# Performance work log

Measured on AMD Instinct MI355X. Metric: run time of the kernel, lower is better.

Reference implementation:

```python
"""One inference step of a hybrid chunk-causal streaming encoder trunk (DEPTH layers).

Each layer is a single mixer sub-layer with parallel head groups (Hymba style):
  h = RMSNorm_pre(x) * (1 + scale(c)) + shift(c)          (adaLN modulation)
  one combined input projection h @ w_in -> columns partitioned into
     stick-breaking group : q, k, v (8 heads x 64) and a SiLU gate (512)
     MLA group            : c_q (384), c_kv (256), shared rotary key (32), SiLU gate (512)
  stick-breaking attention (strictly per-frame causal, no positional encoding)
  multi-head latent attention (block-causal chunk mask, CHUNK = 64, decoupled rotary key)
  branch outputs * SiLU(gate), concatenated -> one output projection w_out
  y = x + gate(c) * RMSNorm_post(out)                   (sandwich norm, adaLN gate)

Inputs:
  x_prompt (BATCH, SEQ, D_MODEL), x_sample (DEC_BATCH, DEC_SEQ, D_MODEL)
  cache_sb_k, cache_sb_v   (DEPTH, DEC_BATCH, PAST_LEN, SB_HEADS, SB_HEAD_DIM)
  cache_mla_ckv            (DEPTH, DEC_BATCH, PAST_LEN, KV_LORA_RANK)   normalised latent
  cache_mla_krope          (DEPTH, DEC_BATCH, PAST_LEN, MLA_ROPE_DIM)   rotated shared key
  c_prompt (BATCH, D_MODEL), c_sample (DEC_BATCH, D_MODEL)
  weights, each with a leading DEPTH axis.
Output tuple:
  (y_prompt (BATCH, SEQ, D_MODEL),
   y_sample (DEC_BATCH, DEC_SEQ, D_MODEL),
   new_sb_k_prompt   (DEPTH, BATCH, SEQ, SB_HEADS, SB_HEAD_DIM),
   new_sb_v_prompt   (DEPTH, BATCH, SEQ, SB_HEADS, SB_HEAD_DIM),
   new_ckv_prompt    (DEPTH, BATCH, SEQ, KV_LORA_RANK),
   new_krope_prompt  (DEPTH, BATCH, SEQ, MLA_ROPE_DIM),
   new_sb_k_sample   (DEPTH, DEC_BATCH, DEC_SEQ, SB_HEADS, SB_HEAD_DIM),
   new_sb_v_sample   (DEPTH, DEC_BATCH, DEC_SEQ, SB_HEADS, SB_HEAD_DIM),
   new_ckv_sample    (DEPTH, DEC_BATCH, DEC_SEQ, KV_LORA_RANK),
   new_krope_sample  (DEPTH, DEC_BATCH, DEC_SEQ, MLA_ROPE_DIM))
"""
import jax, jax.numpy as jnp
from jax import lax

D_MODEL = 1024
BATCH = 32
SEQ = 2048
DEPTH = 1
DEC_BATCH = 16
DEC_SEQ = 64
PAST_LEN = 4096

CHUNK = 64
Q_BLOCK = 128
D_MIX = D_MODEL
SB_WIDTH = D_MIX // 2
MLA_WIDTH = D_MIX - SB_WIDTH
SB_HEAD_DIM = 64
SB_HEADS = SB_WIDTH // SB_HEAD_DIM
MLA_V_DIM = 64
MLA_HEADS = MLA_WIDTH // MLA_V_DIM
MLA_NOPE_DIM = 64
MLA_ROPE_DIM = 32
Q_LORA_RANK = 3 * D_MODEL // 8
KV_LORA_RANK = D_MODEL // 4
ROPE_THETA = 10000.0
EPS = 1e-6
IN_SIZES = (SB_WIDTH, SB_WIDTH, SB_WIDTH, SB_WIDTH,
            Q_LORA_RANK, KV_LORA_RANK, MLA_ROPE_DIM, MLA_WIDTH)
IN_COLS = SB_WIDTH * 4 + Q_LORA_RANK + KV_LORA_RANK + MLA_ROPE_DIM + MLA_WIDTH


def rms_norm(x, g):
    xf = x.astype(jnp.float32)
    y = xf * lax.rsqrt(jnp.mean(xf * xf, axis=-1, keepdims=True) + EPS)
    return (y * g.astype(jnp.float32)).astype(x.dtype)


def rope(x, pos):
    r = x.shape[-1]
    inv_freq = ROPE_THETA ** (-jnp.arange(0, r, 2, dtype=jnp.float32) / r)
    ang = pos.astype(jnp.float32)[:, None] * inv_freq[None, :]
    cos = jnp.cos(ang)[:, None, :]
    sin = jnp.sin(ang)[:, None, :]
    xf = x.astype(jnp.float32)
    x1, x2 = xf[..., : r // 2], xf[..., r // 2:]
    return jnp.concatenate([x1 * cos - x2 * sin, x2 * cos + x1 * sin], axis=-1).astype(x.dtype)


def split_cols(a, sizes):
    out, start = [], 0
    for s in sizes:
        out.append(a[..., start:start + s])
        start += s
    return out


def stick_breaking_block(q, k, v, q_pos, k_pos):
    z = jnp.einsum('bqhd,bkhd->bhqk', q, k).astype(jnp.float32) * (SB_HEAD_DIM ** -0.5)
    causal = k_pos[None, :] < q_pos[:, None]
    log_beta = jax.nn.log_sigmoid(z)
    log_rem = jnp.where(causal, log_beta - z, 0.0)
    tail = lax.cumsum(log_rem, axis=3, reverse=True) - log_rem
    w = jnp.where(causal, jnp.exp(log_beta + tail), 0.0)
    return jnp.einsum('bhqk,bkhd->bqhd', w.astype(v.dtype), v)


def mla_block(q_nope, q_rope, k_nope, k_rope, v, q_pos, k_pos):
    s = (jnp.einsum('bqhn,bkhn->bhqk', q_nope, k_nope)
         + jnp.einsum('bqhr,bkr->bhqk', q_rope, k_rope)).astype(jnp.float32)
    s = s * ((MLA_NOPE_DIM + MLA_ROPE_DIM) ** -0.5)
    visible = (k_pos[None, :] // CHUNK) <= (q_pos[:, None] // CHUNK)
    s = jnp.where(visible, s, jnp.finfo(jnp.float32).min)
    p = jax.nn.softmax(s, axis=-1)
    return jnp.einsum('bhqk,bkhv->bqhv', p.astype(v.dtype), v)


def sweep_query_blocks(fn, qs, kvs, q_pos, k_pos):
    b, t = qs[0].shape[0], qs[0].shape[1]
    if t <= Q_BLOCK:
        return fn(*qs, *kvs, q_pos, k_pos)
    n = t // Q_BLOCK
    qs_b = tuple(jnp.moveaxis(a.reshape(b, n, Q_BLOCK, *a.shape[2:]), 1, 0) for a in qs)

    def one(args):
        blk, pos = args
        return fn(*blk, *kvs, pos, k_pos)

    out = lax.map(one, (qs_b, q_pos.reshape(n, Q_BLOCK)))
    return jnp.moveaxis(out, 0, 1).reshape(b, t, *out.shape[3:])


def mixer_layer(x, c, pos, past_sb_k, past_sb_v, past_ckv, past_krope,
                ada_w, ada_b, pre_g, w_in, q_norm_g, w_uq, kv_norm_g, w_ukv, w_out, post_g):
    b, t, _ = x.shape
    mod = jax.nn.silu(c) @ ada_w + ada_b
    shift, scale, gate = jnp.split(mod[:, None, :], 3, axis=-1)
    h = rms_norm(x, pre_g) * (1.0 + scale) + shift
    proj = h @ w_in
    sb_q, sb_k, sb_v, sb_g, c_q, c_kv, k_rope, mla_g = split_cols(proj, IN_SIZES)
    sb_q = sb_q.reshape(b, t, SB_HEADS, SB_HEAD_DIM)
    sb_k = sb_k.reshape(b, t, SB_HEADS, SB_HEAD_DIM)
    sb_v = sb_v.reshape(b, t, SB_HEADS, SB_HEAD_DIM)
    q = (rms_norm(c_q, q_norm_g) @ w_uq).reshape(b, t, MLA_HEADS, MLA_NOPE_DIM + MLA_ROPE_DIM)
    q_nope = q[..., :MLA_NOPE_DIM]
    q_rope = rope(q[..., MLA_NOPE_DIM:], pos)
    c_kv = rms_norm(c_kv, kv_norm_g)
    k_rope = rope(k_rope[:, :, None, :], pos)[:, :, 0, :]
    if past_sb_k is None:
        all_sb_k, all_sb_v, all_ckv, all_krope, k_pos = sb_k, sb_v, c_kv, k_rope, pos
    else:
        past_len = past_sb_k.shape[1]
        all_sb_k = jnp.concatenate([past_sb_k, sb_k], axis=1)
        all_sb_v = jnp.concatenate([past_sb_v, sb_v], axis=1)
        all_ckv = jnp.concatenate([past_ckv, c_kv], axis=1)
        all_krope = jnp.concatenate([past_krope, k_rope], axis=1)
        k_pos = jnp.concatenate([jnp.arange(past_len, dtype=jnp.int32), pos])
    tk = all_ckv.shape[1]
    kv = (all_ckv @ w_ukv).reshape(b, tk, MLA_HEADS, MLA_NOPE_DIM + MLA_V_DIM)
    k_nope, mla_v = kv[..., :MLA_NOPE_DIM], kv[..., MLA_NOPE_DIM:]
    sb_o = sweep_query_blocks(stick_breaking_block, (sb_q,), (all_sb_k, all_sb_v), pos, k_pos)
    mla_o = sweep_query_blocks(mla_block, (q_nope, q_rope), (k_nope, all_krope, mla_v), pos, k_pos)
    mixed = jnp.concatenate([sb_o.reshape(b, t, SB_WIDTH) * jax.nn.silu(sb_g),
                             mla_o.reshape(b, t, MLA_WIDTH) * jax.nn.silu(mla_g)], axis=-1)
    y = x + gate * rms_norm(mixed @ w_out, post_g)
    return y, sb_k, sb_v, c_kv, k_rope


def setup_inputs(seed: int = 0) -> dict:
    key = jax.random.key(seed)
    ks = jax.random.split(key, 20)
    f32 = jnp.float32
    nrm = lambda k, shape, s=1.0: (jax.random.normal(k, shape, f32) * s)
    return {
        "x_prompt": nrm(ks[0], (BATCH, SEQ, D_MODEL)),
        "x_sample": nrm(ks[1], (DEC_BATCH, DEC_SEQ, D_MODEL)),
        "cache_sb_k": nrm(ks[2], (DEPTH, DEC_BATCH, PAST_LEN, SB_HEADS, SB_HEAD_DIM)),
        "cache_sb_v": nrm(ks[3], (DEPTH, DEC_BATCH, PAST_LEN, SB_HEADS, SB_HEAD_DIM)),
        "cache_mla_ckv": nrm(ks[4], (DEPTH, DEC_BATCH, PAST_LEN, KV_LORA_RANK)),
        "cache_mla_krope": nrm(ks[5], (DEPTH, DEC_BATCH, PAST_LEN, MLA_ROPE_DIM)),
        "c_prompt": nrm(ks[6], (BATCH, D_MODEL)),
        "c_sample": nrm(ks[7], (DEC_BATCH, D_MODEL)),
        "ada_w": nrm(ks[8], (DEPTH, D_MODEL, 3 * D_MODEL), D_MODEL ** -0.5),
        "ada_b": nrm(ks[9], (DEPTH, 3 * D_MODEL), 0.01),
        "pre_norm_g": 1.0 + nrm(ks[10], (DEPTH, D_MODEL), 0.01),
        "w_in": nrm(ks[11], (DEPTH, D_MODEL, IN_COLS), D_MODEL ** -0.5),
        "q_norm_g": 1.0 + nrm(ks[12], (DEPTH, Q_LORA_RANK), 0.01),
        "w_uq": nrm(ks[13], (DEPTH, Q_LORA_RANK, MLA_HEADS * (MLA_NOPE_DIM + MLA_ROPE_DIM)), Q_LORA_RANK ** -0.5),
        "kv_norm_g": 1.0 + nrm(ks[14], (DEPTH, KV_LORA_RANK), 0.01),
        "w_ukv": nrm(ks[15], (DEPTH, KV_LORA_RANK, MLA_HEADS * (MLA_NOPE_DIM + MLA_V_DIM)), KV_LORA_RANK ** -0.5),
        "w_out": nrm(ks[16], (DEPTH, D_MIX, D_MODEL), D_MIX ** -0.5),
        "post_norm_g": 1.0 + nrm(ks[17], (DEPTH, D_MODEL), 0.01),
    }


def reference(x_prompt, x_sample, cache_sb_k, cache_sb_v, cache_mla_ckv, cache_mla_krope,
              c_prompt, c_sample, ada_w, ada_b, pre_norm_g, w_in, q_norm_g, w_uq,
              kv_norm_g, w_ukv, w_out, post_norm_g):
    pos_p = jnp.arange(x_prompt.shape[1], dtype=jnp.int32)
    pos_s = cache_sb_k.shape[2] + jnp.arange(x_sample.shape[1], dtype=jnp.int32)
    yp, ys = x_prompt, x_sample
    sk_p, sv_p, ckv_p, kr_p = [], [], [], []
    sk_s, sv_s, ckv_s, kr_s = [], [], [], []
    for l in range(DEPTH):
        w = (ada_w[l], ada_b[l], pre_norm_g[l], w_in[l], q_norm_g[l], w_uq[l],
             kv_norm_g[l], w_ukv[l], w_out[l], post_norm_g[l])
        yp, a, b_, c_, d_ = mixer_layer(yp, c_prompt, pos_p, None, None, None, None, *w)
        sk_p.append(a); sv_p.append(b_); ckv_p.append(c_); kr_p.append(d_)
        ys, a, b_, c_, d_ = mixer_layer(ys, c_sample, pos_s, cache_sb_k[l], cache_sb_v[l],
                                        cache_mla_ckv[l], cache_mla_krope[l], *w)
        sk_s.append(a); sv_s.append(b_); ckv_s.append(c_); kr_s.append(d_)
    return (yp, ys,
            jnp.stack(sk_p), jnp.stack(sv_p), jnp.stack(ckv_p), jnp.stack(kr_p),
            jnp.stack(sk_s), jnp.stack(sv_s), jnp.stack(ckv_s), jnp.stack(kr_s))
```

## Files before the change

### kernel.hip

```cpp
#include <hip/hip_runtime.h>
#include <hip/hip_cooperative_groups.h>
#include <cstdio>
namespace cg = cooperative_groups;

#define DI __device__ __forceinline__
typedef unsigned short u16;
typedef short bf16x8 __attribute__((ext_vector_type(8)));
typedef short s16x4 __attribute__((ext_vector_type(4)));
typedef float f32x4 __attribute__((ext_vector_type(4)));
typedef float f32x16 __attribute__((ext_vector_type(16)));
typedef unsigned u32x4 __attribute__((ext_vector_type(4)));
typedef unsigned u32x2 __attribute__((ext_vector_type(2)));

constexpr int T_P = 2048, T_S = 64, PAST = 4096;
constexpr int NTOK_P = 65536, NTOK = 66560;
constexpr int TKS = PAST + T_S;
constexpr int NKV = NTOK_P + 16 * TKS;
constexpr int IN_COLS = 3232, NPAD = 3328;
constexpr float EPS = 1e-6f;
constexpr float LOG2E = 1.4426950408889634f;
constexpr float QS_SB = 0.125f * LOG2E;
constexpr float QS_MLA = 0.10206207261596575f * LOG2E;
constexpr float SB_DONE = 7.5e-37f;

constexpr size_t O_YP = 0, O_YS = 67108864, O_SKP = 68157440, O_SVP = 101711872, O_CKVP = 135266304, O_KRP = 152043520,
                 O_SKS = 154140672, O_SVS = 154664960, O_CKVS = 155189248, O_KRS = 155451392;

constexpr size_t OFF_CTR = 0;
constexpr size_t OFF_MOD = 256;
constexpr size_t OFF_ROPE = OFF_MOD + 589824;
constexpr size_t OFF_WIN = OFF_ROPE + 270336;
constexpr size_t OFF_WUQ = OFF_WIN + 6815744;
constexpr size_t OFF_WUKV = OFF_WUQ + 589824;
constexpr size_t OFF_WOUT = OFF_WUKV + 524288;
constexpr size_t OFF_CQSS = OFF_WOUT + 2097152;
constexpr size_t OFF_ROWSS = OFF_CQSS + 532480;
constexpr size_t OFF_H = OFF_ROWSS + 1064960;
constexpr size_t OFF_GATES = OFF_H + 136314880;
constexpr size_t OFF_SBQ = OFF_GATES + 136314880;
constexpr size_t OFF_SBK = OFF_SBQ + 68157440;
constexpr size_t OFF_SBV = OFF_SBK + 68157440;
constexpr size_t OFF_CQ = OFF_SBV + 68157440;
constexpr size_t OFF_CKV = OFF_CQ + 51118080;
constexpr size_t OFF_KROPE = OFF_CKV + 67633152;
constexpr size_t OFF_QMLA = OFF_KROPE + 8454144;
constexpr size_t OFF_KV = OFF_QMLA + 102236160;
constexpr size_t WS_END = OFF_KV + 270532608;

constexpr int LDS_BYTES = 131072 + 4096;

struct P {
  const float *x_prompt, *x_sample, *cache_sb_k, *cache_sb_v, *cache_ckv, *cache_krope, *c_prompt, *c_sample,
      *ada_w, *ada_b, *pre_g, *w_in, *q_norm_g, *w_uq, *kv_norm_g, *w_ukv, *w_out, *post_g;
  float* out;
  char* ws;
};

DI unsigned pk2(float a, float b) {
  typedef __bf16 bf2 __attribute__((ext_vector_type(2)));
  typedef float f2 __attribute__((ext_vector_type(2)));
  f2 v = {a, b};
  bf2 r = __builtin_convertvector(v, bf2);
  return __builtin_bit_cast(unsigned, r);
}
DI u16 bf1(float a) { return (u16)(pk2(a, 0.f) & 0xffffu); }
DI float bflo(unsigned v) { return __uint_as_float(v << 16); }
DI float bfhi(unsigned v) { return __uint_as_float(v & 0xffff0000u); }
DI float silu_f(float x) { return x * __builtin_amdgcn_rcpf(1.f + __builtin_amdgcn_exp2f(-1.4426950408889634f * x)); }
DI float ex2(float x) { return __builtin_amdgcn_exp2f(x); }
DI float lg2(float x) { return __builtin_amdgcn_logf(x); }
DI float wave_sum(float v) {
#pragma unroll
  for (int o = 1; o < 64; o <<= 1) v += __shfl_xor(v, o);
  return v;
}
#define MFMA32(a, b, c) __builtin_amdgcn_mfma_f32_32x32x16_bf16((a), (b), (c), 0, 0, 0)
#define MFMA16(a, b, c) __builtin_amdgcn_mfma_f32_16x16x32_bf16((a), (b), (c), 0, 0, 0)

typedef __attribute__((address_space(3))) s16x4* lds_s16x4_ptr;
DI s16x4 tr_read(const char* ptr) {
  return __builtin_amdgcn_ds_read_tr16_b64_v4i16((lds_s16x4_ptr)(unsigned)(size_t)ptr);
}

DI int win_src_col(int p) {
  if (p < 2432) return p;
  if (p < 2464) return 2688 + (p - 2432);
  if (p < 2560) return -1;
  if (p < 2816) return 2432 + (p - 2560);
  return 2720 + (p - 2816);
}

DI void transpose_w(const float* __restrict__ W, int K, int N, int NP, u16* __restrict__ Wt, const float* __restrict__ kscale,
                    bool perm, int gtid, int gstride) {
  const int nk8 = K / 8;
  for (int e = gtid; e < NP * nk8; e += gstride) {
    const int pcol = e % NP, k8 = e / NP;
    const int c = perm ? win_src_col(pcol) : pcol;
    float v[8];
#pragma unroll
    for (int i = 0; i < 8; ++i) {
      float x = (c >= 0) ? W[(size_t)(k8 * 8 + i) * N + c] : 0.f;
      if (kscale) x *= kscale[k8 * 8 + i];
      v[i] = x;
    }
    u32x4 o = {pk2(v[0], v[1]), pk2(v[2], v[3]), pk2(v[4], v[5]), pk2(v[6], v[7])};
    *(u32x4*)(Wt + (size_t)pcol * K + k8 * 8) = o;
  }
}

DI void mod_job(const P& p, int job, float* lds) {
  const int cc = job % 48, bh = job / 48;
  const int tid = threadIdx.x, lane = tid & 63, w = tid >> 6;
  float* mod = (float*)(p.ws + OFF_MOD);
  __syncthreads();
  for (int e = tid; e < 24 * 1024; e += 512) {
    const int bl = e >> 10, k = e & 1023;
    const int b = bh * 24 + bl;
    const float cv = b < 32 ? p.c_prompt[b * 1024 + k] : p.c_sample[(b - 32) * 1024 + k];
    lds[k * 24 + bl] = silu_f(cv);
  }
  __syncthreads();
  float acc[24];
#pragma unroll
  for (int i = 0; i < 24; ++i) acc[i] = 0.f;
  const int col = cc * 64 + lane;
  for (int k = w * 128; k < w * 128 + 128; k += 16) {
    float wv[16];
#pragma unroll
    for (int u = 0; u < 16; ++u) wv[u] = p.ada_w[(size_t)(k + u) * 3072 + col];
#pragma unroll
    for (int u = 0; u < 16; ++u) {
      const f32x4* s4 = (const f32x4*)(lds + (k + u) * 24);
#pragma unroll
      for (int q = 0; q < 6; ++q) {
        const f32x4 s = s4[q];
        acc[q * 4 + 0] += s.x * wv[u]; acc[q * 4 + 1] += s.y * wv[u]; acc[q * 4 + 2] += s.z * wv[u]; acc[q * 4 + 3] += s.w * wv[u];
      }
    }
  }
  __syncthreads();
#pragma unroll
  for (int i = 0; i < 24; ++i) lds[(w * 24 + i) * 64 + lane] = acc[i];
  __syncthreads();
  for (int e = tid; e < 24 * 64; e += 512) {
    const int bl = e >> 6, l = e & 63;
    float s = 0.f;
#pragma unroll
    for (int ww = 0; ww < 8; ++ww) s += lds[(ww * 24 + bl) * 64 + l];
    const int b = bh * 24 + bl, c = cc * 64 + l;
    mod[b * 3072 + c] = s + p.ada_b[c];
  }
  __syncthreads();
}

DI void phase0(const P& p, char* smem) {
  const int tid = threadIdx.x;
  if (blockIdx.x == 0 && tid < 32) { ((int*)(p.ws + OFF_CTR))[tid] = 0; }
  for (int job = blockIdx.x; job < 96; job += gridDim.x) mod_job(p, job, (float*)smem);
  const bool split = gridDim.x >= 192;
  if (split && blockIdx.x < 96) return;
  const int gtid = (split ? blockIdx.x - 96 : blockIdx.x) * 512 + tid, gstride = (split ? gridDim.x - 96 : gridDim.x) * 512;
  transpose_w(p.w_in, 1024, IN_COLS, NPAD, (u16*)(p.ws + OFF_WIN), nullptr, true, gtid, gstride);
  transpose_w(p.w_uq, 384, 768, 768, (u16*)(p.ws + OFF_WUQ), p.q_norm_g, false, gtid, gstride);
  transpose_w(p.w_ukv, 256, 1024, 1024, (u16*)(p.ws + OFF_WUKV), nullptr, false, gtid, gstride);
  transpose_w(p.w_out, 1024, 1024, 1024, (u16*)(p.ws + OFF_WOUT), nullptr, false, gtid, gstride);
  {
    u16* ckv = (u16*)(p.ws + OFF_CKV);
    for (int e = gtid; e < 16 * PAST * 32; e += gstride) {
      const int c8 = e & 31, s = (e >> 5) & 4095, b = e >> 17;
      const f32x4* src = (const f32x4*)(p.cache_ckv + ((size_t)(b * PAST + s) * 256 + c8 * 8));
      const f32x4 a = src[0], c = src[1];
      u32x4 o = {pk2(a.x, a.y), pk2(a.z, a.w), pk2(c.x, c.y), pk2(c.z, c.w)};
      *(u32x4*)(ckv + ((size_t)(NTOK + b * PAST + s) * 256 + c8 * 8)) = o;
    }
    u16* kr = (u16*)(p.ws + OFF_KROPE);
    for (int e = gtid; e < 16 * PAST * 4; e += gstride) {
// ... 317 lines not shown
    int t_ = threadIdx.x; asm volatile("" : "+v"(t_));
    const int wid_ = __builtin_amdgcn_readfirstlane(t_ >> 6), wr = wid_ >> 2, wc = wid_ & 3, fr = t_ & 15, fq = (t_ >> 4) & 3;
    GAS char* ws_ = (GAS char*)p.ws; GAS float* out_ = (GAS float*)p.out; asm volatile("" : "+s"(ws_), "+s"(out_));
    (void)out_;
    const bool samp = u.pm >= 256;
    const int row0 = u.pm * 256 + wr * 64 + fr;
    const GAS float* cqss = (const GAS float*)(ws_ + OFF_CQSS);
    const GAS float* tab = (const GAS float*)(ws_ + OFF_ROPE);
    GAS u16* dst = (GAS u16*)(ws_ + OFF_QMLA);
#pragma unroll
    for (int ai = 0; ai < 2; ++ai)
#pragma unroll
      for (int m = 0; m < 4; ++m) {
        const int row = row0 + ai * 128 + m * 16;
        const float r = rsqrtf((cqss[row] + cqss[NTOK + row]) * (1.f / 384.f) + EPS) * QS_MLA;
        const int ridx = samp ? 2048 + ((row - NTOK_P) & 63) : (row & 2047);
#pragma unroll
        for (int bj = 0; bj < 2; ++bj) {
          const int gi = u.pn * 8 + bj * 4 + wc;
          f32x4 x1 = acc[ai][bj][m][0] * r, x2 = acc[ai][bj][m][1] * r;
          if (gi % 3 == 2) {
            const f32x4 cs = *(const GAS f32x4*)(tab + ridx * 32 + 4 * fq), sn = *(const GAS f32x4*)(tab + ridx * 32 + 16 + 4 * fq);
            const f32x4 o1 = x1 * cs - x2 * sn, o2 = x2 * cs + x1 * sn;
            x1 = o1; x2 = o2;
          }
          GAS u16* rp = dst + (size_t)row * 768 + gi * 32 + 4 * fq;
          *(GAS u32x2*)(rp) = (u32x2){pk2(x1.x, x1.y), pk2(x1.z, x1.w)};
          *(GAS u32x2*)(rp + 16) = (u32x2){pk2(x2.x, x2.y), pk2(x2.z, x2.w)};
        }
        __builtin_amdgcn_sched_barrier(0);
      }
  }
};

struct EpiG3 {
  static constexpr bool PERM = true;
  P p;
  DI void operator()(const acc_t& acc, const Unit& u, int, int, int, int) const {
    int t_ = threadIdx.x; asm volatile("" : "+v"(t_));
    const int wid_ = __builtin_amdgcn_readfirstlane(t_ >> 6), wr = wid_ >> 2, wc = wid_ & 3, fr = t_ & 15, fq = (t_ >> 4) & 3;
    GAS char* ws_ = (GAS char*)p.ws; GAS float* out_ = (GAS float*)p.out; asm volatile("" : "+s"(ws_), "+s"(out_));
    (void)out_;
    GAS u16* base = (GAS u16*)(ws_ + OFF_KV) + u.pn * 256 + wc * 32 + 8 * fq;
    const int row0 = u.pm * 256 + wr * 64 + fr;
#pragma unroll
    for (int ai = 0; ai < 2; ++ai)
#pragma unroll
      for (int m = 0; m < 4; ++m) { GAS u16* rp = base + (size_t)(row0 + ai * 128 + m * 16) * 1024;
#pragma unroll
        for (int bj = 0; bj < 2; ++bj) *(GAS u32x4*)(rp + bj * 128) = pack8(acc[ai][bj][m][0], acc[ai][bj][m][1]); }
  }
};

struct EpiG4 {
  static constexpr bool PERM = true;
  P p; LAS unsigned char* lds;
  DI void operator()(const acc_t& acc, const Unit& u, int, int, int, int) const {
    int t_ = threadIdx.x; asm volatile("" : "+v"(t_));
    const int wid_ = __builtin_amdgcn_readfirstlane(t_ >> 6), wr = wid_ >> 2, wc = wid_ & 3, fr = t_ & 15, fq = (t_ >> 4) & 3;
    GAS char* ws_ = (GAS char*)p.ws; GAS float* out_ = (GAS float*)p.out; asm volatile("" : "+s"(ws_), "+s"(out_));
    (void)out_;
    const int row0 = u.pm * 256 + wr * 64 + fr;
    float ss[2][4];
#pragma unroll
    for (int ai = 0; ai < 2; ++ai)
#pragma unroll
      for (int m = 0; m < 4; ++m) ss[ai][m] = (sq4(acc[ai][0][m][0]) + sq4(acc[ai][0][m][1])) + (sq4(acc[ai][1][m][0]) + sq4(acc[ai][1][m][1]));
    rowsum_xch(ss, (LAS float*)(lds + XCH_OFF), wr, wc, fr, fq);
    GAS float* rss = (GAS float*)(ws_ + OFF_ROWSS) + (size_t)u.pn * NTOK;
    if (wc == 0 && fq == 0) {
#pragma unroll
      for (int ai = 0; ai < 2; ++ai)
#pragma unroll
        for (int m = 0; m < 4; ++m) rss[row0 + ai * 128 + m * 16] = ss[ai][m];
    }
    GAS u16* base = (GAS u16*)(ws_ + OFF_GATES) + u.pn * 256 + wc * 32 + 8 * fq;
#pragma unroll
    for (int ai = 0; ai < 2; ++ai)
#pragma unroll
      for (int m = 0; m < 4; ++m) { GAS u16* rp = base + (size_t)(row0 + ai * 128 + m * 16) * 1024;
#pragma unroll
        for (int bj = 0; bj < 2; ++bj) *(GAS u32x4*)(rp + bj * 128) = pack8(acc[ai][bj][m][0], acc[ai][bj][m][1]); }
  }
};

DI void gemm_g1(const P& p, char* smem) {
  StaticOrder S; S.init(NTOK, NPAD, gridDim.x, blockIdx.x);
  EpiG1 E{p, (LAS unsigned char*)smem};
  gemm_phase((LAS unsigned char*)smem, (const u16*)(p.ws + OFF_H), (const u16*)(p.ws + OFF_WIN), 1024, S, E);
}
DI void gemm_g23(const P& p, char* smem) {
  { StaticOrder S; S.init(NTOK, 768, gridDim.x, blockIdx.x);
    EpiG2 E{p};
    gemm_phase((LAS unsigned char*)smem, (const u16*)(p.ws + OFF_CQ), (const u16*)(p.ws + OFF_WUQ), 384, S, E); }
  { StaticOrder S; S.init(NKV, 1024, gridDim.x, (blockIdx.x + 128) % gridDim.x);
    EpiG3 E{p};
    gemm_phase((LAS unsigned char*)smem, (const u16*)(p.ws + OFF_CKV), (const u16*)(p.ws + OFF_WUKV), 256, S, E); }
}
DI void gemm_g4(const P& p, char* smem) {
  StaticOrder S; S.init(NTOK, 1024, gridDim.x, blockIdx.x);
  EpiG4 E{p, (LAS unsigned char*)smem};
  gemm_phase((LAS unsigned char*)smem, (const u16*)(p.ws + OFF_H), (const u16*)(p.ws + OFF_WOUT), 1024, S, E);
}

constexpr int KS_SB = 144, KS_MLA = 208, VS = 192;
constexpr int MLA_STAGE = 64 * KS_MLA + 64 * VS;
constexpr int SB_STAGE = 64 * KS_SB + 64 * VS;
constexpr int FLAG_OFF = 65536;

DI void pv_step(const char* Vt, const bf16x8 (&pb)[4], f32x16 (&o)[2], int lane) {
  const int lh = lane >> 5, q4 = (lane & 15) >> 2, p4 = lane & 3, g1 = (lane >> 4) & 1;
  const char* vb = Vt + (4 * lh + q4) * VS + 32 * g1 + 8 * p4;
#pragma unroll
  for (int ks = 0; ks < 4; ++ks) {
#pragma unroll
    for (int dvt = 0; dvt < 2; ++dvt) {
      const s16x4 lo = tr_read(vb + (ks * 16) * VS + dvt * 64);
      const s16x4 hi = tr_read(vb + (ks * 16 + 8) * VS + dvt * 64);
      const bf16x8 vf = __builtin_shufflevector(lo, hi, 0, 1, 2, 3, 4, 5, 6, 7);
      o[dvt] = MFMA32(vf, pb[ks], o[dvt]);
    }
  }
}

DI void pack_p(const f32x16 (&s)[2], bf16x8 (&pb)[4]) {
#pragma unroll
  for (int mt = 0; mt < 2; ++mt)
#pragma unroll
    for (int h = 0; h < 2; ++h) {
      u32x4 t = {pk2(s[mt][8 * h + 0], s[mt][8 * h + 1]), pk2(s[mt][8 * h + 2], s[mt][8 * h + 3]),
                 pk2(s[mt][8 * h + 4], s[mt][8 * h + 5]), pk2(s[mt][8 * h + 6], s[mt][8 * h + 7])};
      pb[mt * 2 + h] = __builtin_bit_cast(bf16x8, t);
    }
}

DI void store_o(const P& p, const f32x16 (&o)[2], float inv, size_t tok, int colbase, int lh) {
  const u16* gates = (const u16*)(p.ws + OFF_GATES);
  u16* mixed = (u16*)(p.ws + OFF_H);
#pragma unroll
  for (int dvt = 0; dvt < 2; ++dvt)
#pragma unroll
    for (int g = 0; g < 4; ++g) {
      const size_t off = tok * 1024 + colbase + dvt * 32 + g * 8 + lh * 4;
      const u32x2 gt = *(const u32x2*)(gates + off);
      u32x2 ov = {pk2(o[dvt][4 * g + 0] * inv * bflo(gt.x), o[dvt][4 * g + 1] * inv * bfhi(gt.x)),
                  pk2(o[dvt][4 * g + 2] * inv * bflo(gt.y), o[dvt][4 * g + 3] * inv * bfhi(gt.y))};
      *(u32x2*)(mixed + off) = ov;
    }
}

DI void mla_item(const P& p, char* smem, int b, int hd, int q0, bool samp) {
  int tid = threadIdx.x; asm volatile("" : "+v"(tid));
  const int w = __builtin_amdgcn_readfirstlane(tid >> 6), lane = tid & 63, l32 = lane & 31, lh = lane >> 5;
  const int nq = samp ? 64 : 256;
  const bool active = (w * 32 < nq);
  const int qw0 = q0 + w * 32;
  const size_t tokrow0 = samp ? (size_t)(NTOK_P + b * 64) : (size_t)b * 2048;
  const int nkb_blk = samp ? 65 : (q0 / 64 + 4);
  const int nkb_w = samp ? 65 : (qw0 / 64 + 1);
  const u16* kv = (const u16*)(p.ws + OFF_KV);
  const u16* krope = (const u16*)(p.ws + OFF_KROPE);
  bf16x8 qf[6];
  if (active) {
    const u16* qp = (const u16*)(p.ws + OFF_QMLA) + (tokrow0 + qw0 + l32) * 768 + hd * 96 + lh * 8;
#pragma unroll
    for (int ks = 0; ks < 6; ++ks) qf[ks] = *(const bf16x8*)(qp + ks * 16);
  } else {
#pragma unroll
    for (int ks = 0; ks < 6; ++ks) qf[ks] = (bf16x8){0, 0, 0, 0, 0, 0, 0, 0};
  }
  u32x4 rkn, rvv, rkr;
  rkr = (u32x4){0, 0, 0, 0};
  auto gload = [&](int kb) {
    const size_t trow0 = samp ? (kb < 64 ? (size_t)(NTOK + b * PAST + kb * 64) : (size_t)(NTOK_P + b * 64)) : (size_t)(b * 2048 + kb * 64);
    const size_t row = trow0 + (tid >> 3);
    const u16* base = kv + row * 1024 + hd * 128 + (tid & 7) * 8;
    rkn = *(const u32x4*)base;
    rvv = *(const u32x4*)(base + 64);
    if (tid < 256) rkr = *(const u32x4*)(krope + (trow0 + (tid >> 2)) * 32 + (tid & 3) * 8);
  };
  auto lstore = [&](int buf) {
    char* Kt = smem + buf * MLA_STAGE; char* Vt = Kt + 64 * KS_MLA;
    *(u32x4*)(Kt + (tid >> 3) * KS_MLA + (tid & 7) * 16) = rkn;
    *(u32x4*)(Vt + (tid >> 3) * VS + (tid & 7) * 16) = rvv;
    if (tid < 256) *(u32x4*)(Kt + (tid >> 2) * KS_MLA + 128 + (tid & 3) * 16) = rkr;
  };
  f32x16 o[2];
#pragma unroll
  for (int i = 0; i < 16; ++i) { o[0][i] = 0.f; o[1][i] = 0.f; }
  float mrun = -1e30f, lsum = 0.f;
  gload(0); lstore(0);
  __syncthreads();
  for (int kb = 0; kb < nkb_blk; ++kb) {
    const bool has_next = kb + 1 < nkb_blk;
    if (has_next) gload(kb + 1);
    if (active && kb < nkb_w) {
      const char* Kt = smem + (kb & 1) * MLA_STAGE; const char* Vt = Kt + 64 * KS_MLA;
      f32x16 s[2];
#pragma unroll
      for (int i = 0; i < 16; ++i) { s[0][i] = 0.f; s[1][i] = 0.f; }
      const char* kp = Kt + l32 * KS_MLA + lh * 16;
#pragma unroll
      for (int ks = 0; ks < 6; ++ks) {
        const bf16x8 a0 = *(const bf16x8*)(kp + ks * 32);
        const bf16x8 a1 = *(const bf16x8*)(kp + 32 * KS_MLA + ks * 32);
        s[0] = MFMA32(a0, qf[ks], s[0]);
        s[1] = MFMA32(a1, qf[ks], s[1]);
      }
      f32x16 e[2];
      float ps0 = 0.f, ps1 = 0.f;
      bool redo = (kb == 0);
      if (!redo) {
#pragma unroll
        for (int i = 0; i < 16; ++i) { e[0][i] = ex2(s[0][i] - mrun); e[1][i] = ex2(s[1][i] - mrun); ps0 += e[0][i]; ps1 += e[1][i]; }
        redo = (__builtin_amdgcn_ballot_w64(!(ps0 + ps1 < 1e18f)) != 0ull);
      }
      if (redo) {
        float mx = fmaxf(s[0][0], s[1][0]);
#pragma unroll
        for (int i = 1; i < 16; ++i) mx = fmaxf(mx, fmaxf(s[0][i], s[1][i]));
        mx = fmaxf(mx, __shfl_xor(mx, 32));
        const float mn = fmaxf(mrun, mx);
        const float alpha = ex2(mrun - mn);
        lsum *= alpha;
#pragma unroll
        for (int i = 0; i < 16; ++i) { o[0][i] *= alpha; o[1][i] *= alpha; }
        mrun = mn;
        ps0 = 0.f; ps1 = 0.f;
#pragma unroll
        for (int i = 0; i < 16; ++i) { e[0][i] = ex2(s[0][i] - mn); e[1][i] = ex2(s[1][i] - mn); ps0 += e[0][i]; ps1 += e[1][i]; }
      }
      lsum += ps0 + ps1;
      bf16x8 pb[4];
      pack_p(e, pb);
      pv_step(Vt, pb, o, lane);
    }
    if (has_next) lstore((kb + 1) & 1);
    __syncthreads();
  }
  if (active) {
    const float lt = lsum + __shfl_xor(lsum, 32);
    store_o(p, o, 1.f / lt, tokrow0 + qw0 + l32, 512 + hd * 64, lh);
  }
}

constexpr int SB_NS = 6;
DI void sb_item(const P& p, char* smem, int b, int hd, int q0, bool samp) {
  int tid = threadIdx.x; asm volatile("" : "+v"(tid));
  const int w = __builtin_amdgcn_readfirstlane(tid >> 6), lane = tid & 63, l32 = lane & 31, lh = lane >> 5;
  const int nq = samp ? 64 : 256;
  const bool active = (w * 32 < nq);
  const int qw0 = q0 + w * 32;
  const int qpos_w0 = samp ? PAST + qw0 : qw0;
  const size_t tokrow0 = samp ? (size_t)(NTOK_P + b * 64) : (size_t)b * 2048;
  const int dw = samp ? 64 : (q0 >> 6) + (w >> 1);
  const int d_min = samp ? 64 : (q0 >> 6), d_cnt = samp ? 1 : 4;
  int* flags = (int*)(smem + SB_NS * SB_STAGE);
  bf16x8 qf[4];
  if (active) {
    const u16* qp = (const u16*)(p.ws + OFF_SBQ) + (tokrow0 + qw0 + l32) * 512 + hd * 64 + lh * 8;
#pragma unroll
    for (int ks = 0; ks < 4; ++ks) qf[ks] = *(const bf16x8*)(qp + ks * 16);
  } else {
#pragma unroll
    for (int ks = 0; ks < 4; ++ks) qf[ks] = (bf16x8){0, 0, 0, 0, 0, 0, 0, 0};
  }
  const int r = tid >> 3, c = tid & 7;
  const float* nk = p.out + (samp ? O_SKS : O_SKP);
  const float* nv = p.out + (samp ? O_SVS : O_SVP);
  auto src_off = [&](int kb) -> size_t {
    return samp ? (kb < 64 ? ((size_t)(b * PAST + kb * 64 + r) * 8 + hd) * 64 + c * 8 : (size_t)(b * 64 + r) * 512 + hd * 64 + c * 8)
                : ((size_t)b * 2048 + (size_t)kb * 64 + r) * 512 + hd * 64 + c * 8;
  };
  {
    f32x4 pk[4][2], pv[4][2];
#pragma unroll
    for (int i = 0; i < 4; ++i) {
      if (i < d_cnt) {
        const size_t off = src_off(d_min + i);
        const f32x4* ks = (const f32x4*)(nk + off); const f32x4* vs = (const f32x4*)(nv + off);
        pk[i][0] = ks[0]; pk[i][1] = ks[1]; pv[i][0] = vs[0]; pv[i][1] = vs[1];
      }
    }
#pragma unroll
    for (int i = 0; i < 4; ++i) {
      if (i < d_cnt) {
        char* Kt = smem + ((d_min + i) % SB_NS) * SB_STAGE; char* Vt = Kt + 64 * KS_SB;
        *(u32x4*)(Kt + r * KS_SB + c * 16) = pack8(pk[i][0], pk[i][1]);
        *(u32x4*)(Vt + r * VS + c * 16) = pack8(pv[i][0], pv[i][1]);
      }
    }
  }
  f32x4 fk0, fk1, fv0, fv1;
  fk0 = fk1 = fv0 = fv1 = (f32x4){0.f, 0.f, 0.f, 0.f};
  auto gload = [&](int kb) {
    const size_t off = src_off(kb);
    const f32x4* ks = (const f32x4*)((samp ? p.cache_sb_k : nk) + off);
    const f32x4* vs = (const f32x4*)((samp ? p.cache_sb_v : nv) + off);
    fk0 = ks[0]; fk1 = ks[1]; fv0 = vs[0]; fv1 = vs[1];
  };
  auto lstore = [&](int kb) {
    char* Kt = smem + (kb % SB_NS) * SB_STAGE; char* Vt = Kt + 64 * KS_SB;
    *(u32x4*)(Kt + r * KS_SB + c * 16) = pack8(fk0, fk1);
    *(u32x4*)(Vt + r * VS + c * 16) = pack8(fv0, fv1);
  };
  f32x16 o[2];
#pragma unroll
  for (int i = 0; i < 16; ++i) { o[0][i] = 0.f; o[1][i] = 0.f; }
  float Pg = 1.f;
  bool done = false;
  __syncthreads();
  for (int t = 0;; ++t) {
    const int kbn = d_min - (t + 1);
    const bool has_next = kbn >= 0;
    if (has_next) gload(kbn);
    const int kbw = dw - t;
    if (active && !done && kbw >= 0) {
      const char* Kt = smem + (kbw % SB_NS) * SB_STAGE; const char* Vt = Kt + 64 * KS_SB;
      f32x16 s[2];
#pragma unroll
      for (int i = 0; i < 16; ++i) { s[0][i] = 0.f; s[1][i] = 0.f; }
      const char* kp = Kt + l32 * KS_SB + lh * 16;
#pragma unroll
      for (int ks = 0; ks < 4; ++ks) {
        const bf16x8 a0 = *(const bf16x8*)(kp + ks * 32);
        const bf16x8 a1 = *(const bf16x8*)(kp + 32 * KS_SB + ks * 32);
        s[0] = MFMA32(a0, qf[ks], s[0]);
        s[1] = MFMA32(a1, qf[ks], s[1]);
      }
      const int qpos = qpos_w0 + l32;
      const int kt0 = kbw * 64 + lh * 4;
      const bool diag = (kbw * 64 + 63 >= qpos_w0);
      f32x16 om[2];
#pragma unroll
      for (int mt = 0; mt < 2; ++mt)
#pragma unroll
        for (int i = 0; i < 16; ++i) {
          const float z = __builtin_amdgcn_fmed3f(s[mt][i], -126.f, 126.f);
          const float e = ex2(-z);
          const float bt = __builtin_amdgcn_rcpf(1.f + e);
          s[mt][i] = bt; om[mt][i] = e * bt;
        }
      if (__builtin_amdgcn_readfirstlane((int)diag)) {
#pragma unroll
        for (int mt = 0; mt < 2; ++mt)
#pragma unroll
          for (int i = 0; i < 16; ++i) {
            const bool cz = (kt0 + mt * 32 + (i >> 2) * 8 + (i & 3)) < qpos;
            s[mt][i] = cz ? s[mt][i] : 0.f;
            om[mt][i] = cz ? om[mt][i] : 1.f;
          }
      }
      float R[8], Ro[8];
#pragma unroll
      for (int k8 = 0; k8 < 8; ++k8) {
        const int mt = k8 >> 2, g = k8 & 3;
        R[k8] = (om[mt][4 * g] * om[mt][4 * g + 1]) * (om[mt][4 * g + 2] * om[mt][4 * g + 3]);
      }
#pragma unroll
      for (int k8 = 0; k8 < 8; ++k8) Ro[k8] = __shfl_xor(R[k8], 32);
#pragma unroll
      for (int k8 = 7; k8 >= 0; --k8) {
        const int mt = k8 >> 2, g = k8 & 3;
        const float t3 = lh == 0 ? Pg * Ro[k8] : Pg;
        const float t2 = t3 * om[mt][4 * g + 3];
        const float t1 = t2 * om[mt][4 * g + 2];
        const float t0 = t1 * om[mt][4 * g + 1];
        s[mt][4 * g + 3] *= t3;
        s[mt][4 * g + 2] *= t2;
        s[mt][4 * g + 1] *= t1;
        s[mt][4 * g + 0] *= t0;
        Pg *= R[k8] * Ro[k8];
      }
      bf16x8 pb[4];
      pack_p(s, pb);
      pv_step(Vt, pb, o, lane);
      done = (__builtin_amdgcn_ballot_w64(Pg < SB_DONE) == ~0ull);
    }
    if (lane == 0) flags[(t & 1) * 8 + w] = (!active || done || kbw < 1) ? 1 : 0;
    if (has_next) lstore(kbn);
    __syncthreads();
    int alld = 1;
#pragma unroll
    for (int i = 0; i < 8; ++i) alld &= flags[(t & 1) * 8 + i];
    if (alld) break;
  }
  if (active) store_o(p, o, 1.f, tokrow0 + qw0 + l32, hd * 64, lh);
}

DI void attn_phase(const P& p, char* smem) {
  __shared__ int s_item;
  int* ctr = (int*)(p.ws + OFF_CTR);
  constexpr int N_MS = 128, N_SS = 128, N_MP = 2048, N_SP = 2048, N_ALL = N_MS + N_SS + N_MP + N_SP;
  if (threadIdx.x == 0) s_item = atomicAdd(ctr, 1);
  __syncthreads();
  int item = s_item;
  while (item < N_ALL) {
    __syncthreads();
    int nxt = 0;
    if (threadIdx.x == 0) nxt = atomicAdd(ctr, 1);
    int it = item;
    if (it < N_MS) { mla_item(p, smem, it >> 3, it & 7, 0, true); }
    else if ((it -= N_MS) < N_SS) { sb_item(p, smem, it >> 3, it & 7, 0, true); }
    else if ((it -= N_SS) < N_MP) { const int qt = 7 - (it >> 8), bh = it & 255; mla_item(p, smem, bh >> 3, bh & 7, qt * 256, false); }
    else { it -= N_MP; const int qt = 7 - (it >> 8), bh = it & 255; sb_item(p, smem, bh >> 3, bh & 7, qt * 256, false); }
    if (threadIdx.x == 0) s_item = nxt;
    __syncthreads();
    item = s_item;
  }
}

DI void phase_fin(const P& p) {
  const int lane = threadIdx.x & 63, gw = blockIdx.x * 8 + (threadIdx.x >> 6), ngw = gridDim.x * 8;
  const float* mod = (const float*)(p.ws + OFF_MOD);
  const float* rss = (const float*)(p.ws + OFF_ROWSS);
  const u16* outp = (const u16*)(p.ws + OFF_GATES);
  const f32x4* pg4 = (const f32x4*)p.post_g;
  for (int row = gw * 2; row < NTOK; row += ngw * 2) {
    const float* xr; int bm;
    if (row < NTOK_P) { xr = p.x_prompt + (size_t)row * 1024; bm = row >> 11; }
    else { xr = p.x_sample + (size_t)(row - NTOK_P) * 1024; bm = 32 + ((row - NTOK_P) >> 6); }
    const f32x4* x4 = (const f32x4*)xr;
    const u32x2* o2 = (const u32x2*)(outp + (size_t)row * 1024);
    f32x4 xv[2][4]; u32x2 ov[2][4];
#pragma unroll
    for (int j = 0; j < 4; ++j) { xv[0][j] = x4[lane + 64 * j]; xv[1][j] = x4[256 + lane + 64 * j]; ov[0][j] = o2[lane + 64 * j]; ov[1][j] = o2[256 + lane + 64 * j]; }
    const float s0 = (rss[row] + rss[NTOK + row]) + (rss[2 * NTOK + row] + rss[3 * NTOK + row]);
    const float s1 = (rss[row + 1] + rss[NTOK + row + 1]) + (rss[2 * NTOK + row + 1] + rss[3 * NTOK + row + 1]);
    const float r0 = rsqrtf(s0 * (1.f / 1024.f) + EPS), r1 = rsqrtf(s1 * (1.f / 1024.f) + EPS);
    const f32x4* gt4 = (const f32x4*)(mod + bm * 3072 + 2048);
    f32x4* y4 = (f32x4*)(p.out + (size_t)row * 1024);
#pragma unroll
    for (int j = 0; j < 4; ++j) {
      const int c4 = lane + 64 * j;
      const f32x4 m = gt4[c4] * pg4[c4];
      const f32x4 m0 = m * r0, m1 = m * r1;
      f32x4 y;
      y.x = xv[0][j].x + m0.x * bflo(ov[0][j].x); y.y = xv[0][j].y + m0.y * bfhi(ov[0][j].x);
      y.z = xv[0][j].z + m0.z * bflo(ov[0][j].y); y.w = xv[0][j].w + m0.w * bfhi(ov[0][j].y);
      y4[c4] = y;
      y.x = xv[1][j].x + m1.x * bflo(ov[1][j].x); y.y = xv[1][j].y + m1.y * bfhi(ov[1][j].x);
      y.z = xv[1][j].z + m1.z * bflo(ov[1][j].y); y.w = xv[1][j].w + m1.w * bfhi(ov[1][j].y);
      y4[256 + c4] = y;
    }
  }
}

__global__ void __launch_bounds__(512) sbmla_fwd(P p, int ph_lo, int ph_hi) {
  extern __shared__ __attribute__((aligned(16))) char smem[];
  cg::grid_group grid = cg::this_grid();
#ifndef REP_PHASE
#define REP_PHASE -1
#endif
#define PHASE(i, call) if (ph_lo <= (i) && (i) < ph_hi) { call; \
    if (REP_PHASE == (i)) { grid.sync(); if ((i) == 4) { if (blockIdx.x == 0 && threadIdx.x == 0) *(int*)(p.ws + OFF_CTR) = 0; grid.sync(); } call; } \
    if ((i) + 1 < ph_hi) grid.sync(); }
  PHASE(0, phase0(p, smem))
  PHASE(1, phase1(p))
  PHASE(2, gemm_g1(p, smem))
  PHASE(3, gemm_g23(p, smem))
  PHASE(4, attn_phase(p, smem))
  PHASE(5, gemm_g4(p, smem))
  PHASE(6, phase_fin(p))
#undef PHASE
}

#ifndef N_LAUNCH_SPLIT
#define N_LAUNCH_SPLIT 0
#endif

extern "C" void kernel_launch(void* const* d_in, const int* in_sizes, int n_in, void* d_out, int out_size, void* d_ws, size_t ws_size,
                              hipStream_t stream) {
  static int grid_blocks = 0;
  if (grid_blocks == 0) {
    if (n_in != 18 || ws_size < WS_END) { fprintf(stderr, "kernel_launch: unexpected n_in %d or ws_size %zu (need %zu)\n", n_in, ws_size, (size_t)WS_END); grid_blocks = -1; return; }
    int dev = 0, cus = 0, per_cu = 0;
    hipGetDevice(&dev);
    hipDeviceGetAttribute(&cus, hipDeviceAttributeMultiprocessorCount, dev);
    if (hipFuncSetAttribute((const void*)sbmla_fwd, hipFuncAttributeMaxDynamicSharedMemorySize, LDS_BYTES) != hipSuccess)
      fprintf(stderr, "kernel_launch: hipFuncSetAttribute failed\n");
    if (hipOccupancyMaxActiveBlocksPerMultiprocessor(&per_cu, (const void*)sbmla_fwd, 512, LDS_BYTES) != hipSuccess || per_cu < 1) {
      fprintf(stderr, "kernel_launch: occupancy query gave %d\n", per_cu); per_cu = 1;
    }
    (void)hipGetLastError();
    grid_blocks = cus * per_cu;
    if (grid_blocks > 256) grid_blocks = 256;
    fprintf(stderr, "kernel_launch: grid %d (cus %d per_cu %d)\n", grid_blocks, cus, per_cu);
  }
  if (grid_blocks < 0) return;
  P p{};
  const float** pp = (const float**)&p;
  for (int i = 0; i < 18; ++i) pp[i] = (const float*)d_in[i];
  p.out = (float*)d_out;
  p.ws = (char*)d_ws;
#if N_LAUNCH_SPLIT
  for (int ph = 0; ph < 7; ++ph) {
    int lo = ph, hi = ph + 1;
    hipLaunchKernelGGL(sbmla_fwd, dim3(grid_blocks), dim3(512), LDS_BYTES, stream, p, lo, hi);
  }
#else
  int lo = 0, hi = 7;
  void* args[] = {&p, &lo, &hi};
  hipError_t e = hipLaunchCooperativeKernel((const void*)sbmla_fwd, dim3(grid_blocks), dim3(512), args, LDS_BYTES, stream);
  if (e != hipSuccess) fprintf(stderr, "cooperative launch failed: %s (grid %d)\n", hipGetErrorString(e), grid_blocks);
#endif
}
```

Measured before the change: 1.687 ms.

## Process two MLA heads per decode block and loosen stick-breaking early-exit threshold

```diff
diff --git a/kernel.hip b/kernel.hip
--- a/kernel.hip
+++ b/kernel.hip
@@ -21,7 +21,7 @@
 constexpr float LOG2E = 1.4426950408889634f;
 constexpr float QS_SB = 0.125f * LOG2E;
 constexpr float QS_MLA = 0.10206207261596575f * LOG2E;
-constexpr float SB_DONE = 7.5e-37f;
+constexpr float SB_DONE = 1e-13f;
 
 constexpr size_t O_YP = 0, O_YS = 67108864, O_SKP = 68157440, O_SVP = 101711872, O_CKVP = 135266304, O_KRP = 152043520,
                  O_SKS = 154140672, O_SVS = 154664960, O_CKVS = 155189248, O_KRS = 155451392;
@@ -645,9 +645,11 @@
 DI void mla_item(const P& p, char* smem, int b, int hd, int q0, bool samp) {
   int tid = threadIdx.x; asm volatile("" : "+v"(tid));
   const int w = __builtin_amdgcn_readfirstlane(tid >> 6), lane = tid & 63, l32 = lane & 31, lh = lane >> 5;
-  const int nq = samp ? 64 : 256;
-  const bool active = (w * 32 < nq);
-  const int qw0 = q0 + w * 32;
+  const bool active = samp ? (w < 4) : true;
+  const int hw = samp ? hd + (w >> 1) : hd;
+  const int qw0 = samp ? (w & 1) * 32 : q0 + w * 32;
+  constexpr int STG = 2 * MLA_STAGE;
+  const int hoff = samp ? (w >> 1) * MLA_STAGE : 0;
   const size_t tokrow0 = samp ? (size_t)(NTOK_P + b * 64) : (size_t)b * 2048;
   const int nkb_blk = samp ? 65 : (q0 / 64 + 4);
   const int nkb_w = samp ? 65 : (qw0 / 64 + 1);
@@ -655,28 +657,46 @@
   const u16* krope = (const u16*)(p.ws + OFF_KROPE);
   bf16x8 qf[6];
   if (active) {
-    const u16* qp = (const u16*)(p.ws + OFF_QMLA) + (tokrow0 + qw0 + l32) * 768 + hd * 96 + lh * 8;
+    const u16* qp = (const u16*)(p.ws + OFF_QMLA) + (tokrow0 + qw0 + l32) * 768 + hw * 96 + lh * 8;
 #pragma unroll
     for (int ks = 0; ks < 6; ++ks) qf[ks] = *(const bf16x8*)(qp + ks * 16);
   } else {
 #pragma unroll
     for (int ks = 0; ks < 6; ++ks) qf[ks] = (bf16x8){0, 0, 0, 0, 0, 0, 0, 0};
   }
-  u32x4 rkn, rvv, rkr;
-  rkr = (u32x4){0, 0, 0, 0};
+  u32x4 rkn, rvv, rkr, rkn2, rvv2;
+  rkr = rkn2 = rvv2 = (u32x4){0, 0, 0, 0};
   auto gload = [&](int kb) {
     const size_t trow0 = samp ? (kb < 64 ? (size_t)(NTOK + b * PAST + kb * 64) : (size_t)(NTOK_P + b * 64)) : (size_t)(b * 2048 + kb * 64);
-    const size_t row = trow0 + (tid >> 3);
-    const u16* base = kv + row * 1024 + hd * 128 + (tid & 7) * 8;
-    rkn = *(const u32x4*)base;
-    rvv = *(const u32x4*)(base + 64);
-    if (tid < 256) rkr = *(const u32x4*)(krope + (trow0 + (tid >> 2)) * 32 + (tid & 3) * 8);
+    if (samp) {
+      const int h2 = tid >> 8, u = tid & 255;
+      const u16* base = kv + (trow0 + (u >> 3)) * 1024 + (hd + h2) * 128 + (u & 7) * 8;
+      rkn = *(const u32x4*)base; rvv = *(const u32x4*)(base + 64);
+      rkn2 = *(const u32x4*)(base + 32 * 1024); rvv2 = *(const u32x4*)(base + 32 * 1024 + 64);
+      rkr = *(const u32x4*)(krope + (trow0 + (u >> 2)) * 32 + (u & 3) * 8);
+    } else {
+      const size_t row = trow0 + (tid >> 3);
+      const u16* base = kv + row * 1024 + hd * 128 + (tid & 7) * 8;
+      rkn = *(const u32x4*)base;
+      rvv = *(const u32x4*)(base + 64);
+      if (tid < 256) rkr = *(const u32x4*)(krope + (trow0 + (tid >> 2)) * 32 + (tid & 3) * 8);
+    }
   };
   auto lstore = [&](int buf) {
-    char* Kt = smem + buf * MLA_STAGE; char* Vt = Kt + 64 * KS_MLA;
-    *(u32x4*)(Kt + (tid >> 3) * KS_MLA + (tid & 7) * 16) = rkn;
-    *(u32x4*)(Vt + (tid >> 3) * VS + (tid & 7) * 16) = rvv;
-    if (tid < 256) *(u32x4*)(Kt + (tid >> 2) * KS_MLA + 128 + (tid & 3) * 16) = rkr;
+    if (samp) {
+      const int h2 = tid >> 8, u = tid & 255;
+      char* Kt = smem + buf * STG + h2 * MLA_STAGE; char* Vt = Kt + 64 * KS_MLA;
+      *(u32x4*)(Kt + (u >> 3) * KS_MLA + (u & 7) * 16) = rkn;
+      *(u32x4*)(Kt + (32 + (u >> 3)) * KS_MLA + (u & 7) * 16) = rkn2;
+      *(u32x4*)(Vt + (u >> 3) * VS + (u & 7) * 16) = rvv;
+      *(u32x4*)(Vt + (32 + (u >> 3)) * VS + (u & 7) * 16) = rvv2;
+      *(u32x4*)(Kt + (u >> 2) * KS_MLA + 128 + (u & 3) * 16) = rkr;
+    } else {
+      char* Kt = smem + buf * STG; char* Vt = Kt + 64 * KS_MLA;
+      *(u32x4*)(Kt + (tid >> 3) * KS_MLA + (tid & 7) * 16) = rkn;
+      *(u32x4*)(Vt + (tid >> 3) * VS + (tid & 7) * 16) = rvv;
+      if (tid < 256) *(u32x4*)(Kt + (tid >> 2) * KS_MLA + 128 + (tid & 3) * 16) = rkr;
+    }
   };
   f32x16 o[2];
 #pragma unroll
@@ -688,10 +708,11 @@
     const bool has_next = kb + 1 < nkb_blk;
     if (has_next) gload(kb + 1);
     if (active && kb < nkb_w) {
-      const char* Kt = smem + (kb & 1) * MLA_STAGE; const char* Vt = Kt + 64 * KS_MLA;
+      const char* Kt = smem + (kb & 1) * STG + hoff; const char* Vt = Kt + 64 * KS_MLA;
       f32x16 s[2];
-#pragma unroll
-      for (int i = 0; i < 16; ++i) { s[0][i] = 0.f; s[1][i] = 0.f; }
+      const float cinit = (kb == 0) ? 0.f : -mrun;
+#pragma unroll
+      for (int i = 0; i < 16; ++i) { s[0][i] = cinit; s[1][i] = cinit; }
       const char* kp = Kt + l32 * KS_MLA + lh * 16;
 #pragma unroll
       for (int ks = 0; ks < 6; ++ks) {
@@ -705,7 +726,7 @@
       bool redo = (kb == 0);
       if (!redo) {
 #pragma unroll
-        for (int i = 0; i < 16; ++i) { e[0][i] = ex2(s[0][i] - mrun); e[1][i] = ex2(s[1][i] - mrun); ps0 += e[0][i]; ps1 += e[1][i]; }
+        for (int i = 0; i < 16; ++i) { e[0][i] = ex2(s[0][i]); e[1][i] = ex2(s[1][i]); ps0 += e[0][i]; ps1 += e[1][i]; }
         redo = (__builtin_amdgcn_ballot_w64(!(ps0 + ps1 < 1e18f)) != 0ull);
       }
       if (redo) {
@@ -713,15 +734,15 @@
 #pragma unroll
         for (int i = 1; i < 16; ++i) mx = fmaxf(mx, fmaxf(s[0][i], s[1][i]));
         mx = fmaxf(mx, __shfl_xor(mx, 32));
-        const float mn = fmaxf(mrun, mx);
-        const float alpha = ex2(mrun - mn);
+        const float up = (kb == 0) ? mx : fmaxf(mx, 0.f);
+        const float alpha = (kb == 0) ? 0.f : ex2(-up);
         lsum *= alpha;
 #pragma unroll
         for (int i = 0; i < 16; ++i) { o[0][i] *= alpha; o[1][i] *= alpha; }
-        mrun = mn;
+        mrun = (kb == 0) ? mx : mrun + up;
         ps0 = 0.f; ps1 = 0.f;
 #pragma unroll
-        for (int i = 0; i < 16; ++i) { e[0][i] = ex2(s[0][i] - mn); e[1][i] = ex2(s[1][i] - mn); ps0 += e[0][i]; ps1 += e[1][i]; }
+        for (int i = 0; i < 16; ++i) { e[0][i] = ex2(s[0][i] - up); e[1][i] = ex2(s[1][i] - up); ps0 += e[0][i]; ps1 += e[1][i]; }
       }
       lsum += ps0 + ps1;
       bf16x8 pb[4];
@@ -733,7 +754,7 @@
   }
   if (active) {
     const float lt = lsum + __shfl_xor(lsum, 32);
-    store_o(p, o, 1.f / lt, tokrow0 + qw0 + l32, 512 + hd * 64, lh);
+    store_o(p, o, 1.f / lt, tokrow0 + qw0 + l32, 512 + hw * 64, lh);
   }
 }
 
@@ -884,7 +905,7 @@
 DI void attn_phase(const P& p, char* smem) {
   __shared__ int s_item;
   int* ctr = (int*)(p.ws + OFF_CTR);
-  constexpr int N_MS = 128, N_SS = 128, N_MP = 2048, N_SP = 2048, N_ALL = N_MS + N_SS + N_MP + N_SP;
+  constexpr int N_MS = 64, N_SS = 128, N_MP = 2048, N_SP = 2048, N_ALL = N_MS + N_SS + N_MP + N_SP;
   if (threadIdx.x == 0) s_item = atomicAdd(ctr, 1);
   __syncthreads();
   int item = s_item;
@@ -893,7 +914,7 @@
     int nxt = 0;
     if (threadIdx.x == 0) nxt = atomicAdd(ctr, 1);
     int it = item;
-    if (it < N_MS) { mla_item(p, smem, it >> 3, it & 7, 0, true); }
+    if (it < N_MS) { mla_item(p, smem, it >> 2, (it & 3) * 2, 0, true); }
     else if ((it -= N_MS) < N_SS) { sb_item(p, smem, it >> 3, it & 7, 0, true); }
     else if ((it -= N_SS) < N_MP) { const int qt = 7 - (it >> 8), bh = it & 255; mla_item(p, smem, bh >> 3, bh & 7, qt * 256, false); }
     else { it -= N_MP; const int qt = 7 - (it >> 8), bh = it & 255; sb_item(p, smem, bh >> 3, bh & 7, qt * 256, false); }
```

Result: faster. 1.618 ms (-4.1%).
